# Performance work log

Measured on AMD Instinct MI355X. Metric: run time of the kernel, lower is better.

The kernel has to match this reference:

```python
import jax, jax.numpy as jnp
from jax import lax
import numpy as np


D_MODEL = 1024
BATCH = 4
SEQ = 8192
DEPTH = 2
DEC_BATCH = 1
DEC_SEQ = 16384

GRID_W = 64
HEAD_DIM = 64
NA_HEADS = 8
NA_KH_MAX = 8
NA_KW = 16
MLA_HEADS = 8
MLA_Q_RANK = 384
MLA_KV_RANK = 256
MLA_NOPE = 64
MLA_ROPE = 32
MLA_V = 64
MLA_THETA = 10000.0
GQA_Q_HEADS = 16
GQA_KV_HEADS = 4
WINDOW = 128
ROPE_THETA = 500000.0
ROT_DIM = HEAD_DIM // 4
D_FF = 2816
CONV_W = 3
BLOCK_Q = 128
ALPHA = (2 * DEPTH) ** 0.25
BETA = (8 * DEPTH) ** -0.25
NORM_EPS = 1e-5
NA_WIDTH = NA_HEADS * HEAD_DIM
L0_IN = 3 * NA_WIDTH + MLA_Q_RANK + MLA_KV_RANK + MLA_ROPE
L1_IN = (GQA_Q_HEADS + 2 * GQA_KV_HEADS) * HEAD_DIM


def layer_norm(x, g, b):
    xf = x.astype(jnp.float32)
    mu = jnp.mean(xf, axis=-1, keepdims=True)
    xc = xf - mu
    var = jnp.mean(xc * xc, axis=-1, keepdims=True)
    y = xc * lax.rsqrt(var + NORM_EPS)
    return (y * g.astype(jnp.float32) + b.astype(jnp.float32)).astype(x.dtype)


def rms_norm(x, g):
    xf = x.astype(jnp.float32)
    y = xf * lax.rsqrt(jnp.mean(xf * xf, axis=-1, keepdims=True) + NORM_EPS)
    return (y * g.astype(jnp.float32)).astype(x.dtype)


def rope(x, theta, rot_dim):
    S = x.shape[1]
    half = rot_dim // 2
    inv = 1.0 / (theta ** (jnp.arange(0, rot_dim, 2, dtype=jnp.float32) / rot_dim))
    ang = jnp.arange(S, dtype=jnp.float32)[:, None] * inv[None, :]
    cos = jnp.cos(ang)[None, :, None, :]
    sin = jnp.sin(ang)[None, :, None, :]
    xr = x[..., :rot_dim].astype(jnp.float32)
    x1, x2 = xr[..., :half], xr[..., half:]
    rot = jnp.concatenate([x1 * cos - x2 * sin, x2 * cos + x1 * sin], axis=-1)
    return jnp.concatenate([rot.astype(x.dtype), x[..., rot_dim:]], axis=-1)


def neighbourhood_attention(q, k, v, rpb):
    B, S, H, dh = q.shape
    rows = S // GRID_W
    kh = min(NA_KH_MAX, rows)
    n = kh * NA_KW
    col = jnp.arange(GRID_W)
    cs = jnp.clip(col - NA_KW // 2, 0, GRID_W - NA_KW)
    key_cols = cs[:, None] + jnp.arange(NA_KW)[None, :]
    dc = jnp.broadcast_to((key_cols - col[:, None])[:, None, :], (GRID_W, kh, NA_KW))
    scale = dh ** -0.5

    def one_row(args):
        q_r, r = args
        rs = jnp.clip(r - kh // 2, 0, rows - kh)
        key_rows = rs + jnp.arange(kh)
        idx = (key_rows[None, :, None] * GRID_W + key_cols[:, None, :]).reshape(GRID_W, n)
        dr = jnp.broadcast_to((key_rows - r)[None, :, None], (GRID_W, kh, NA_KW))
        bias = rpb[:, dr + NA_KH_MAX - 1, dc + NA_KW - 1].reshape(H, GRID_W, n)
        k_g = k[:, idx]
        v_g = v[:, idx]
        s = jnp.einsum('bqhd,bqnhd->bhqn', q_r, k_g).astype(jnp.float32) * scale
        s = s + bias.astype(jnp.float32)[None]
        p = jax.nn.softmax(s, axis=-1).astype(v.dtype)
        return jnp.einsum('bhqn,bqnhd->bqhd', p, v_g)

    q_rows = q.reshape(B, rows, GRID_W, H, dh).transpose(1, 0, 2, 3, 4)
    out = lax.map(one_row, (q_rows, jnp.arange(rows)))
    return out.transpose(1, 0, 2, 3, 4).reshape(B, S, H * dh)


def mla_attention(q_nope, q_rope, k_nope, k_rope, v):
    B, S, H, _ = q_nope.shape
    nb = S // BLOCK_Q
    scale = (MLA_NOPE + MLA_ROPE) ** -0.5

    def blk(args):
        qn, qr = args
        s = jnp.einsum('bqhd,bkhd->bhqk', qn, k_nope) + jnp.einsum('bqhr,bkr->bhqk', qr, k_rope)
        p = jax.nn.softmax(s.astype(jnp.float32) * scale, axis=-1).astype(v.dtype)
        return jnp.einsum('bhqk,bkhd->bqhd', p, v)

    def to_blocks(t):
        return t.reshape(B, nb, BLOCK_Q, *t.shape[2:]).swapaxes(0, 1)

    out = lax.map(blk, (to_blocks(q_nope), to_blocks(q_rope)))
    return out.swapaxes(0, 1).reshape(B, S, H * MLA_V)


def window_gqa_sink(q, k, v, sinks):
    B, S, Hq, dh = q.shape
    Hkv = k.shape[2]
    G = Hq // Hkv
    nb = S // BLOCK_Q
    pad = ((0, 0), (BLOCK_Q, BLOCK_Q), (0, 0), (0, 0))
    kp = jnp.pad(k, pad).reshape(B, nb + 2, BLOCK_Q, Hkv, dh)
    vp = jnp.pad(v, pad).reshape(B, nb + 2, BLOCK_Q, Hkv, dh)
    kb = jnp.concatenate([kp[:, :-2], kp[:, 1:-1], kp[:, 2:]], axis=2)
    vb = jnp.concatenate([vp[:, :-2], vp[:, 1:-1], vp[:, 2:]], axis=2)
    qb = q.reshape(B, nb, BLOCK_Q, Hkv, G, dh)
    s = jnp.einsum('bnqkgd,bnjkd->bnkgqj', qb, kb).astype(jnp.float32) * (dh ** -0.5)
    blk = jnp.arange(nb)[:, None, None]
    qpos = blk * BLOCK_Q + jnp.arange(BLOCK_Q)[None, :, None]
    kpos = (blk - 1) * BLOCK_Q + jnp.arange(3 * BLOCK_Q)[None, None, :]
    valid = (jnp.abs(qpos - kpos) <= WINDOW) & (kpos >= 0) & (kpos < S)
    s = jnp.where(valid[None, :, None, None], s, -jnp.inf)
    sink = sinks.astype(jnp.float32).reshape(1, 1, Hkv, G, 1, 1)
    m = jnp.maximum(jnp.max(s, axis=-1, keepdims=True), sink)
    p = jnp.exp(s - m)
    p = (p / (jnp.sum(p, axis=-1, keepdims=True) + jnp.exp(sink - m))).astype(v.dtype)
    out = jnp.einsum('bnkgqj,bnjkd->bnqkgd', p, vb)
    return out.reshape(B, S, Hq * dh)


def even_layer(x, w_in, rpb, g_qn, w_q_up, g_kvn, w_kv_up, w_out, ln_g, ln_b):
    B, S, _ = x.shape
    h = x @ w_in
    sizes = [NA_WIDTH, NA_WIDTH, NA_WIDTH, MLA_Q_RANK, MLA_KV_RANK]
    splits = [int(c) for c in np.cumsum(sizes)]
    qa, ka, va, q_lat, kv_lat, k_r = jnp.split(h, splits, axis=-1)
    shp = (B, S, NA_HEADS, HEAD_DIM)
    a_out = neighbourhood_attention(qa.reshape(shp), ka.reshape(shp), va.reshape(shp), rpb)
    qm = (rms_norm(q_lat, g_qn) @ w_q_up).reshape(B, S, MLA_HEADS, MLA_NOPE + MLA_ROPE)
    q_nope = qm[..., :MLA_NOPE]
    q_rope = rope(qm[..., MLA_NOPE:], MLA_THETA, MLA_ROPE)
    kvm = (rms_norm(kv_lat, g_kvn) @ w_kv_up).reshape(B, S, MLA_HEADS, MLA_NOPE + MLA_V)
    k_nope, v_m = kvm[..., :MLA_NOPE], kvm[..., MLA_NOPE:]
    k_rope = rope(k_r[:, :, None, :], MLA_THETA, MLA_ROPE)[:, :, 0]
    b_out = mla_attention(q_nope, q_rope, k_nope, k_rope, v_m)
    mix = jnp.concatenate([a_out, b_out], axis=-1) @ w_out
    return layer_norm(ALPHA * x + mix, ln_g, ln_b)


def odd_layer(x, w_in, sinks, w_out, ln_g, ln_b):
    B, S, _ = x.shape
    h = x @ w_in
    qw = GQA_Q_HEADS * HEAD_DIM
    kw = GQA_KV_HEADS * HEAD_DIM
    q, k, v = jnp.split(h, [qw, qw + kw], axis=-1)
    q = rope(q.reshape(B, S, GQA_Q_HEADS, HEAD_DIM), ROPE_THETA, ROT_DIM)
    k = rope(k.reshape(B, S, GQA_KV_HEADS, HEAD_DIM), ROPE_THETA, ROT_DIM)
    v = v.reshape(B, S, GQA_KV_HEADS, HEAD_DIM)
    mix = window_gqa_sink(q, k, v, sinks) @ w_out
    return layer_norm(ALPHA * x + mix, ln_g, ln_b)


def channel_block(x, w_up, conv_w, conv_b, w_down, ln_g, ln_b):
    S = x.shape[1]
    h = x @ w_up
    hp = jnp.pad(h, ((0, 0), (CONV_W // 2, CONV_W // 2), (0, 0)))
    h = sum(hp[:, j:j + S] * conv_w[j] for j in range(CONV_W)) + conv_b
    gate, val = jnp.split(h, 2, axis=-1)
    y = (jax.nn.gelu(gate, approximate=False) * val) @ w_down
    return layer_norm(ALPHA * x + y, ln_g, ln_b)


def encoder(x, even_params, odd_params, ffn_params):
    for layer in range(DEPTH):
        if layer % 2 == 0:
            x = even_layer(x, *even_params)
        else:
            x = odd_layer(x, *odd_params)
        x = channel_block(x, *ffn_params[layer])
    return x


def setup_inputs(seed: int = 0) -> dict:
    key = jax.random.key(seed)
    ks = iter(jax.random.split(key, 40))

    def nrm(shape, scale):
        return jax.random.normal(next(ks), shape, jnp.float32) * scale

    def gain(n):
        return 1.0 + nrm((n,), 0.01)

    d = D_MODEL
    inp = {}
    inp['x_prompt'] = nrm((BATCH, SEQ, d), 1.0)
    inp['x_sample'] = nrm((DEC_BATCH, DEC_SEQ, d), 1.0)
    inp['l0_w_in'] = nrm((d, L0_IN), d ** -0.5)
    inp['l0_rpb'] = nrm((NA_HEADS, 2 * NA_KH_MAX - 1, 2 * NA_KW - 1), 0.1)
    inp['l0_g_q_norm'] = gain(MLA_Q_RANK)
    inp['l0_w_q_up'] = nrm((MLA_Q_RANK, MLA_HEADS * (MLA_NOPE + MLA_ROPE)), MLA_Q_RANK ** -0.5)
    inp['l0_g_kv_norm'] = gain(MLA_KV_RANK)
    inp['l0_w_kv_up'] = nrm((MLA_KV_RANK, MLA_HEADS * (MLA_NOPE + MLA_V)), MLA_KV_RANK ** -0.5)
    inp['l0_w_out'] = nrm((NA_WIDTH + MLA_HEADS * MLA_V, d), BETA * (NA_WIDTH + MLA_HEADS * MLA_V) ** -0.5)
    inp['l0_ln1_g'] = gain(d)
    inp['l0_ln1_b'] = nrm((d,), 0.01)
    inp['l0_ffn_w_up'] = nrm((d, 2 * D_FF), d ** -0.5)
    inp['l0_ffn_conv_w'] = nrm((CONV_W, 2 * D_FF), CONV_W ** -0.5)
    inp['l0_ffn_conv_b'] = nrm((2 * D_FF,), 0.01)
    inp['l0_ffn_w_down'] = nrm((D_FF, d), BETA * D_FF ** -0.5)
    inp['l0_ln2_g'] = gain(d)
    inp['l0_ln2_b'] = nrm((d,), 0.01)
    inp['l1_w_in'] = nrm((d, L1_IN), d ** -0.5)
    inp['l1_sinks'] = nrm((GQA_Q_HEADS,), 1.0)
    inp['l1_w_out'] = nrm((GQA_Q_HEADS * HEAD_DIM, d), BETA * (GQA_Q_HEADS * HEAD_DIM) ** -0.5)
    inp['l1_ln1_g'] = gain(d)
    inp['l1_ln1_b'] = nrm((d,), 0.01)
    inp['l1_ffn_w_up'] = nrm((d, 2 * D_FF), d ** -0.5)
    inp['l1_ffn_conv_w'] = nrm((CONV_W, 2 * D_FF), CONV_W ** -0.5)
    inp['l1_ffn_conv_b'] = nrm((2 * D_FF,), 0.01)
    inp['l1_ffn_w_down'] = nrm((D_FF, d), BETA * D_FF ** -0.5)
    inp['l1_ln2_g'] = gain(d)
    inp['l1_ln2_b'] = nrm((d,), 0.01)
    return inp


def reference(x_prompt, x_sample,
              l0_w_in, l0_rpb, l0_g_q_norm, l0_w_q_up, l0_g_kv_norm, l0_w_kv_up, l0_w_out,
              l0_ln1_g, l0_ln1_b, l0_ffn_w_up, l0_ffn_conv_w, l0_ffn_conv_b, l0_ffn_w_down,
              l0_ln2_g, l0_ln2_b,
              l1_w_in, l1_sinks, l1_w_out, l1_ln1_g, l1_ln1_b,
              l1_ffn_w_up, l1_ffn_conv_w, l1_ffn_conv_b, l1_ffn_w_down, l1_ln2_g, l1_ln2_b):
    even_params = (l0_w_in, l0_rpb, l0_g_q_norm, l0_w_q_up, l0_g_kv_norm, l0_w_kv_up,
                   l0_w_out, l0_ln1_g, l0_ln1_b)
    odd_params = (l1_w_in, l1_sinks, l1_w_out, l1_ln1_g, l1_ln1_b)
    ffn_params = [
        (l0_ffn_w_up, l0_ffn_conv_w, l0_ffn_conv_b, l0_ffn_w_down, l0_ln2_g, l0_ln2_b),
        (l1_ffn_w_up, l1_ffn_conv_w, l1_ffn_conv_b, l1_ffn_w_down, l1_ln2_g, l1_ln2_b),
    ]
    y_prompt = encoder(x_prompt, even_params, odd_params, ffn_params)
    y_sample = encoder(x_sample, even_params, odd_params, ffn_params)
    return (y_prompt, y_sample)
```

## Files before the change

kernel.hip:

```cpp
#include <hip/hip_runtime.h>
#include <hip/hip_cooperative_groups.h>
#include <cstdio>
namespace cg = cooperative_groups;

#ifndef PROBE_MASK
#define PROBE_MASK 0x0
#endif
#ifndef PROBE_SYNCS
#define PROBE_SYNCS 0
#endif
#ifndef MEGA
#define MEGA 1
#endif

typedef _Float16 hf;
typedef _Float16 h8 __attribute__((ext_vector_type(8)));
typedef _Float16 h4 __attribute__((ext_vector_type(4)));
typedef float f4 __attribute__((ext_vector_type(4)));
typedef float f16v __attribute__((ext_vector_type(16)));
#define MFMA32(a, b, c) __builtin_amdgcn_mfma_f32_32x32x16_f16((a), (b), (c), 0, 0, 0)
#define MFMA16(a, b, c) __builtin_amdgcn_mfma_f32_16x16x32_f16((a), (b), (c), 0, 0, 0)
#define DI __device__ __forceinline__
#define LAS __attribute__((address_space(3)))

constexpr int NT = 512;
constexpr int T = 49152;
constexpr int TP = 32768;
constexpr int DM = 1024;
constexpr int DFF = 2816;
constexpr float LOG2E = 1.4426950408889634f;
constexpr float ALPHA = 1.4142135623730951f;
constexpr float EPS = 1e-5f;
constexpr float NEG_BIG = -1e30f;

constexpr size_t SZ_WIN0 = (size_t)2304 * 1024 * 2, SZ_WQUP = (size_t)768 * 384 * 2, SZ_WKVUP = (size_t)1024 * 256 * 2,
                 SZ_WOUT = (size_t)1024 * 1024 * 2, SZ_WUP = (size_t)5632 * 1024 * 2, SZ_WDN = (size_t)1024 * 2816 * 2,
                 SZ_WIN1 = (size_t)1536 * 1024 * 2;
constexpr size_t OFF_WIN0 = 0, OFF_WQUP = OFF_WIN0 + SZ_WIN0, OFF_WKVUP = OFF_WQUP + SZ_WQUP, OFF_WOUT0 = OFF_WKVUP + SZ_WKVUP,
                 OFF_WUP0 = OFF_WOUT0 + SZ_WOUT, OFF_WDN0 = OFF_WUP0 + SZ_WUP, OFF_WIN1 = OFF_WDN0 + SZ_WDN, OFF_WOUT1 = OFF_WIN1 + SZ_WIN1,
                 OFF_WUP1 = OFF_WOUT1 + SZ_WOUT, OFF_WDN1 = OFF_WUP1 + SZ_WUP, OFF_ROPEM = OFF_WDN1 + SZ_WDN;
constexpr size_t SZ_ROPEM = (size_t)16384 * 16 * 4 * 2, SZ_ROPEG = (size_t)16384 * 8 * 4 * 2;
constexpr size_t OFF_ROPEG = OFF_ROPEM + SZ_ROPEM, OFF_SS = OFF_ROPEG + SZ_ROPEG, SZ_SS = (size_t)T * 8 * 4;
constexpr size_t OFF_R1 = OFF_SS + SZ_SS, SZ_R1 = (size_t)T * 1024 * 2;
constexpr size_t OFF_R2 = OFF_R1 + SZ_R1, SZ_R2 = (size_t)T * 1024 * 2;
constexpr size_t OFF_R3 = OFF_R2 + SZ_R2, SZ_R3 = (size_t)T * 2816 * 2;
constexpr size_t OFF_BAR = OFF_R3 + SZ_R3;
constexpr size_t WS_END = OFF_BAR + 16384;
constexpr size_t OFF_XH = OFF_R1, OFF_QM = OFF_R1;
constexpr size_t OFF_AO = OFF_R2, OFF_QL = OFF_R2, OFF_KVL = OFF_R2 + (size_t)T * 384 * 2;
constexpr size_t OFF_U = OFF_R3;
constexpr size_t OFF_QA = OFF_R3, OFF_KA = OFF_QA + (size_t)T * 512 * 2, OFF_VAT = OFF_KA + (size_t)T * 512 * 2, OFF_KN = OFF_VAT + (size_t)T * 512 * 2,
                 OFF_VMT = OFF_KN + (size_t)T * 512 * 2, OFF_KR = OFF_VMT + (size_t)T * 512 * 2;
constexpr size_t OFF_Q1 = OFF_R3, OFF_K1 = OFF_Q1 + (size_t)T * 1024 * 2, OFF_V1T = OFF_K1 + (size_t)T * 256 * 2;
static_assert(OFF_KR + (size_t)T * 32 * 2 <= WS_END, "L0 attention buffers overflow R3");
static_assert(OFF_V1T + (size_t)T * 256 * 2 <= WS_END, "L1 attention buffers overflow R3");

constexpr int CST = 132;
constexpr int LDS_BYTES = 256 * CST * 4;
constexpr int SWA_TILE = 64 * 72 * 2 + 64 * 68 * 2;
constexpr int LDS_ST = 8 * SWA_TILE;
constexpr int LDS_TOTAL = LDS_ST + 16;

static_assert(LDS_ST >= LDS_BYTES, "barrier words must sit behind every phase's LDS image");
struct Params {
    const float* in[28];
    float* out;
    char* ws;
};

DI void seq_of(int t, int& s0, int& L) { if (t < TP) { s0 = t & ~8191; L = 8192; } else { s0 = TP; L = 16384; } }
DI const float* xrow(const Params& p, int t) { return t < TP ? p.in[0] + (size_t)t * DM : p.in[1] + (size_t)(t - TP) * DM; }
DI h8 cvt8(f4 a, f4 b, float s) { h8 v; v[0] = (hf)(a[0] * s); v[1] = (hf)(a[1] * s); v[2] = (hf)(a[2] * s); v[3] = (hf)(a[3] * s); v[4] = (hf)(b[0] * s); v[5] = (hf)(b[1] * s); v[6] = (hf)(b[2] * s); v[7] = (hf)(b[3] * s); return v; }
DI int tid_opaque() { int t = threadIdx.x; asm volatile("" : "+v"(t)); return t; }
DI float wave_sum(float v) { v += __shfl_xor(v, 32); v += __shfl_xor(v, 16); v += __shfl_xor(v, 8); v += __shfl_xor(v, 4); v += __shfl_xor(v, 2); v += __shfl_xor(v, 1); return v; }

DI void prep_weight(const float* __restrict__ src, const float* __restrict__ g, hf* __restrict__ dst, int K, int Nsrc, int Npad, int mode, char* smem) {
    hf* tl = (hf*)smem;
    const int tid = tid_opaque(), nn = tid & 63, kq = tid >> 6, on = tid >> 3, oc = tid & 7;
    const int ntn = Npad >> 6, ntk = K >> 6;
    for (int tile = blockIdx.x; tile < ntn * ntk; tile += gridDim.x) {
        const int tn = tile % ntn, tk = tile / ntn, n0 = tn * 64, k0 = tk * 64;
        int c0 = n0;
        if (mode == 1) { const int t = n0 >> 7; c0 = (n0 & 64) ? (DFF + t * 64) : (t * 64); }
        const int col = c0 + nn;
        __syncthreads();
#pragma unroll
        for (int r = 0; r < 8; ++r) {
            const int kk = kq + 8 * r;
            float x = 0.f;
            if (col < Nsrc) { x = src[(size_t)(k0 + kk) * Nsrc + col]; if (g) x *= g[k0 + kk]; }
            tl[nn * 72 + kk] = (hf)x;
        }
        __syncthreads();
        *(h8*)(dst + (size_t)(n0 + on) * K + k0 + oc * 8) = *(const h8*)(tl + on * 72 + oc * 8);
    }
}

__device__ void phase_prep(const Params& p, char* smem) {
    const long gtid = (long)blockIdx.x * NT + tid_opaque(), gs = (long)gridDim.x * NT;
    char* ws = p.ws;
    prep_weight(p.in[2], nullptr, (hf*)(ws + OFF_WIN0), 1024, 2208, 2304, 0, smem);
    prep_weight(p.in[5], p.in[4], (hf*)(ws + OFF_WQUP), 384, 768, 768, 0, smem);
    prep_weight(p.in[7], p.in[6], (hf*)(ws + OFF_WKVUP), 256, 1024, 1024, 0, smem);
    prep_weight(p.in[8], nullptr, (hf*)(ws + OFF_WOUT0), 1024, 1024, 1024, 0, smem);
    prep_weight(p.in[11], nullptr, (hf*)(ws + OFF_WUP0), 1024, 5632, 5632, 1, smem);
    prep_weight(p.in[14], nullptr, (hf*)(ws + OFF_WDN0), 2816, 1024, 1024, 0, smem);
    prep_weight(p.in[17], nullptr, (hf*)(ws + OFF_WIN1), 1024, 1536, 1536, 0, smem);
    prep_weight(p.in[19], nullptr, (hf*)(ws + OFF_WOUT1), 1024, 1024, 1024, 0, smem);
    prep_weight(p.in[22], nullptr, (hf*)(ws + OFF_WUP1), 1024, 5632, 5632, 1, smem);
    prep_weight(p.in[25], nullptr, (hf*)(ws + OFF_WDN1), 2816, 1024, 1024, 0, smem);
    hf* xh = (hf*)(ws + OFF_XH);
    for (long idx = gtid; idx < (long)T * 128; idx += gs) {
        const int t = (int)(idx >> 7), c = (int)(idx & 127) * 8;
        const float* xr = xrow(p, t) + c;
        const f4 a = *(const f4*)xr, b = *(const f4*)(xr + 4);
        *(h8*)(xh + (size_t)t * DM + c) = cvt8(a, b, 1.f);
    }
    float* rm = (float*)(ws + OFF_ROPEM); float* rg = (float*)(ws + OFF_ROPEG);
    for (long idx = gtid; idx < 16384L * 24; idx += gs) {
        const int pos = (int)(idx / 24), i = (int)(idx % 24);
        double inv;
        if (i < 16) inv = exp2(-(double)i / 16.0 * 13.287712379549449);
        else inv = exp2(-(double)(i - 16) / 8.0 * 18.931568569324174);
        const float angf = (float)pos * (float)inv;
        const double ang = (double)angf;
        const float c = (float)cos(ang), s = (float)sin(ang);
        if (i < 16) { rm[(size_t)pos * 32 + i] = c; rm[(size_t)pos * 32 + 16 + i] = s; }
        else { rg[(size_t)pos * 16 + (i - 16)] = c; rg[(size_t)pos * 16 + 8 + (i - 16)] = s; }
    }
}

constexpr int HTB = 128 * 64 * 2;
DI int lds_byte(int r, int c) { const int st = (r >> 4) * 2 + (c >> 5), rr = r & 15, cc = c & 31, ob = rr * 64 + cc * 2; return st * 1024 + (ob ^ (((ob >> 9) & 1) << 5)); }
DI void stage_rc(int b, int& R, int& C) { const int st = b / 1024, sb = b % 1024, swz = sb ^ (((sb >> 9) & 1) << 5); R = (st >> 1) * 16 + swz / 64; C = (st & 1) * 32 + (swz % 64) / 2; }

DI void tile_coords(int L, int nM, int nN, int& pm, int& pn) {
    const int nwg = nM * nN;
    int wgid = L; { const int q = nwg / 8, r = nwg % 8, xcd = wgid % 8, off = wgid / 8; wgid = (xcd < r ? xcd * (q + 1) : r * (q + 1) + (xcd - r) * q) + off; }
    const int nig = 8 * nN, gid = wgid / nig, fm = gid * 8, gsz = (nM - fm) < 8 ? (nM - fm) : 8;
    pm = fm + ((wgid % nig) % gsz); pn = (wgid % nig) / gsz;
}

DI void gemm256(const hf* __restrict__ A, int lda, int arow0, const hf* __restrict__ Bt, int K, int bcol, LAS char* lds, f4 (&acc)[2][2][4][2]) {
    const int tid = tid_opaque(), wid = __builtin_amdgcn_readfirstlane(tid >> 6), lane = tid & 63, wr = wid >> 2, wc = wid & 3, fr = lane & 15, fq = lane >> 4;
// ... 254 lines not shown
    hf* Q1 = (hf*)(ws + OFF_Q1); hf* K1 = (hf*)(ws + OFF_K1); hf* V1t = (hf*)(ws + OFF_V1T);
    const float* rg = (const float*)(ws + OFF_ROPEG);
    const int tid = tid_opaque(), cc = tid & 15, rb = tid >> 4;
    if (tn >= 10) { store_transposed<128, false>(C, 0, V1t + (size_t)(tn - 10) * 128 * T, m0); return; }
    int s0, L; seq_of(m0, s0, L);
    const int cw8 = cc & 7;
    hf* dst = tn < 8 ? Q1 : K1; const int ld = tn < 8 ? 1024 : 256, cbase = (tn < 8 ? tn : tn - 8) * 128;
    const float scale = tn < 8 ? 0.125f * LOG2E : 1.f;
#pragma unroll
    for (int i = 0; i < 8; ++i) {
        const int r = rb + 32 * i, t = m0 + r, pos = t - s0;
        f4 a, b; ld8(C, r, 8 * cc, a, b);
        if (cw8 < 2) {
            f4 pa, pb;
            if (cw8 == 0) ld8(C, r, 8 * cc + 8, pa, pb); else ld8(C, r, 8 * cc - 8, pa, pb);
            const float* cs = rg + (size_t)pos * 16;
            const float sg = cw8 == 0 ? -1.f : 1.f;
#pragma unroll
            for (int j = 0; j < 4; ++j) {
                a[j] = a[j] * cs[j] + sg * pa[j] * cs[8 + j];
                b[j] = b[j] * cs[4 + j] + sg * pb[j] * cs[12 + j];
            }
        }
        *(h8*)(dst + (size_t)t * ld + cbase + 8 * cc) = cvt8(a, b, scale);
    }
}

enum { G_IN0 = 0, G_UP = 1, G_RES_IN = 2, G_RES = 3, G_FFN = 4, G_IN1 = 5 };
template <int KIND, int HALF_> DI void run_epi(const Params& p, float* C, int m0, int pn, bool second, int s0, int L, int pos0, const float* cw, const float* cb) {
    const int tn = pn * 2 + HALF_;
    if (KIND == G_IN0) epi_in0(p, C, m0, tn);
    else if (KIND == G_UP) { if (!second) epi_qup(p, C, m0, tn); else epi_kvup(p, C, m0, tn); }
    else if (KIND == G_RES_IN) epi_res(p, C, m0, tn, true);
    else if (KIND == G_RES) epi_res(p, C, m0, tn, false);
    else if (KIND == G_FFN) epi_ffn(p, C, s0, L, pos0, tn, cw, cb);
    else epi_in1(p, C, m0, tn);
}
template <int KIND>
__device__ void phase_gemm(const Params& p, char* smem, const hf* A, int K, const hf* W, int nN, const float* cw, const float* cb) {
    LAS char* lds = (LAS char*)smem;
    float* C = (float*)smem;
    const int nM = KIND == G_FFN ? 197 : 192;
    const int ntile = KIND == G_UP ? 192 * 7 : nM * nN;
    for (int Lx = blockIdx.x; Lx < ntile; Lx += gridDim.x) {
        int pm, pn; const hf* Ax = A; const hf* Wx = W; int Kx = K; bool second = false;
        if (KIND == G_UP) {
            if (Lx < 192 * 3) tile_coords(Lx, 192, 3, pm, pn);
            else { tile_coords(Lx - 192 * 3, 192, 4, pm, pn); second = true; Ax = (const hf*)(p.ws + OFF_KVL); Wx = (const hf*)(p.ws + OFF_WKVUP); Kx = 256; }
        } else tile_coords(Lx, nM, nN, pm, pn);
        int arow0 = pm * 256, s0 = 0, L = 0, pos0 = 0;
        if (KIND == G_FFN) {
            int ti;
            if (pm < 132) { s0 = (pm / 33) * 8192; L = 8192; ti = pm % 33; } else { s0 = TP; L = 16384; ti = pm - 132; }
            pos0 = 254 * ti - 1; arow0 = s0 + pos0;
        }
        f4 acc[2][2][4][2];
        gemm256(Ax, Kx, arow0, Wx, Kx, pn * 256, lds, acc);
        const int m0 = pm * 256;
        stage_half<0>(acc, C);
        run_epi<KIND, 0>(p, C, m0, pn, second, s0, L, pos0, cw, cb);
        stage_half<1>(acc, C);
        run_epi<KIND, 1>(p, C, m0, pn, second, s0, L, pos0, cw, cb);
    }
}

enum { AT_MLA = 0, AT_NA = 1, AT_SWA = 2 };
struct AttnArgs {
    const hf* Q; int qs;
    const hf* K; int ks;
    const hf* Kx;
    const hf* Vt;
    hf* O;
    int t0;
    int kt0;
    int nkt;
    int R0, rows, kr0;
    int qpos0, kpos0; float sink;
};

template <int DQK, int MODE>
DI void attn_item(const AttnArgs& a, char* smem) {
    constexpr int KST = DQK + 8, VST = 68, KCH = 64 * DQK / 8;
    constexpr int NKC = (KCH + NT - 1) / NT;
    hf* Ks = (hf*)smem;
    hf* Vs = Ks + 64 * KST;
    const float* biasL = (const float*)(smem + 24576);
    const int tid = tid_opaque(), lane = tid & 63, wave = tid >> 6, ql = lane & 31, h = lane >> 5;
    const int qrow = 32 * wave + ql;
    h8 qf[DQK / 16];
    {
        const hf* qp = a.Q + (size_t)(a.t0 + qrow) * a.qs + 8 * h;
#pragma unroll
        for (int s = 0; s < DQK / 16; ++s) qf[s] = *(const h8*)(qp + 16 * s);
    }
    float m = NEG_BIG, l = 0.f;
    if (MODE == AT_SWA) { m = a.sink; l = (h == 0) ? 1.f : 0.f; }
    f16v o[2];
#pragma unroll
    for (int e = 0; e < 16; ++e) { o[0][e] = 0.f; o[1][e] = 0.f; }
    int qr = 0, qc = 0, rsq = 0, csq = 0;
    if (MODE == AT_NA) {
        qr = a.R0 + (qrow >> 6); qc = qrow & 63;
        rsq = qr - 4; rsq = rsq < 0 ? 0 : (rsq > a.rows - 8 ? a.rows - 8 : rsq);
        csq = qc - 8; csq = csq < 0 ? 0 : (csq > 48 ? 48 : csq);
    }
    const int pq = a.qpos0 + qrow;
    const int pqw = a.qpos0 + 32 * wave;
    h8 rk[NKC], rv;
    auto load_tile = [&](int kt) {
        const int tok0 = a.kt0 + 64 * kt;
#pragma unroll
        for (int i = 0; i < NKC; ++i) {
            const int c = tid + NT * i, row = c / (DQK / 8), kc = c % (DQK / 8);
            if (c < KCH) {
                if (MODE == AT_MLA && kc >= 8) rk[i] = *(const h8*)(a.Kx + (size_t)(tok0 + row) * 32 + (kc - 8) * 8);
                else rk[i] = *(const h8*)(a.K + (size_t)(tok0 + row) * a.ks + kc * 8);
            }
        }
        { const int d = tid >> 3, kc = tid & 7; rv = *(const h8*)(a.Vt + (size_t)d * T + tok0 + kc * 8); }
    };
    load_tile(0);
    for (int kt = 0; kt < a.nkt; ++kt) {
        __syncthreads();
#pragma unroll
        for (int i = 0; i < NKC; ++i) {
            const int c = tid + NT * i, row = c / (DQK / 8), kc = c % (DQK / 8);
            if (c < KCH) *(h8*)(Ks + row * KST + kc * 8) = rk[i];
        }
        {
            const int d = tid >> 3, kc = tid & 7;
            h4 lo, hi; lo[0] = rv[0]; lo[1] = rv[1]; lo[2] = rv[2]; lo[3] = rv[3]; hi[0] = rv[4]; hi[1] = rv[5]; hi[2] = rv[6]; hi[3] = rv[7];
            *(h4*)(Vs + d * VST + kc * 8) = lo; *(h4*)(Vs + d * VST + kc * 8 + 4) = hi;
        }
        __syncthreads();
        if (kt + 1 < a.nkt) load_tile(kt + 1);
        bool active = true;
        if (MODE == AT_NA) { const int kr = a.kr0 + kt; active = (kr >= rsq) && (kr < rsq + 8); }
        if (MODE == AT_SWA) { const int pk0 = a.kpos0 + 64 * kt; active = (pk0 <= pqw + 31 + 128) && (pk0 + 63 >= pqw - 128); }
        if (active) {
            f16v x[2];
#pragma unroll
            for (int i = 0; i < 2; ++i) {
#pragma unroll
                for (int e = 0; e < 16; ++e) x[i][e] = 0.f;
                const hf* kp = Ks + (32 * i + ql) * KST + 8 * h;
#pragma unroll
                for (int s = 0; s < DQK / 16; ++s) { const h8 kf = *(const h8*)(kp + 16 * s); x[i] = MFMA32(kf, qf[s], x[i]); }
            }
            if (MODE == AT_NA) {
                const int kr = a.kr0 + kt;
                const int brow = (kr - qr + 7) * 31;
#pragma unroll
                for (int i = 0; i < 2; ++i)
#pragma unroll
                    for (int e = 0; e < 16; ++e) {
                        const int kcol = 32 * i + (e & 3) + 8 * (e >> 2) + 4 * h;
                        const bool v = (kcol >= csq) && (kcol < csq + 16);
                        const int bi = v ? (brow + kcol - qc + 15) : 0;
                        const float bb = biasL[bi];
                        x[i][e] = v ? (x[i][e] + bb) : NEG_BIG;
                    }
            } else if (MODE == AT_SWA) {
                const int pk0 = a.kpos0 + 64 * kt;
#pragma unroll
                for (int i = 0; i < 2; ++i)
#pragma unroll
                    for (int e = 0; e < 16; ++e) {
                        const int pk = pk0 + 32 * i + (e & 3) + 8 * (e >> 2) + 4 * h;
                        const int dd = pq - pk;
                        const bool v = (dd <= 128) && (dd >= -128);
                        x[i][e] = v ? x[i][e] : NEG_BIG;
                    }
            }
            float mx = x[0][0];
#pragma unroll
            for (int e = 1; e < 16; ++e) mx = fmaxf(mx, x[0][e]);
#pragma unroll
            for (int e = 0; e < 16; ++e) mx = fmaxf(mx, x[1][e]);
            mx = fmaxf(mx, __shfl_xor(mx, 32));
            const float mnew = fmaxf(m, mx);
            const float alpha = __builtin_amdgcn_exp2f(m - mnew);
            m = mnew;
            float ps = 0.f;
#pragma unroll
            for (int i = 0; i < 2; ++i)
#pragma unroll
                for (int e = 0; e < 16; ++e) { const float pv = __builtin_amdgcn_exp2f(x[i][e] - mnew); x[i][e] = pv; ps += pv; }
            l = l * alpha + ps;
#pragma unroll
            for (int e = 0; e < 16; ++e) { o[0][e] *= alpha; o[1][e] *= alpha; }
#pragma unroll
            for (int i = 0; i < 2; ++i)
#pragma unroll
                for (int sp = 0; sp < 2; ++sp) {
                    h8 pf;
#pragma unroll
                    for (int j = 0; j < 8; ++j) pf[j] = (hf)x[i][8 * sp + j];
#pragma unroll
                    for (int dt = 0; dt < 2; ++dt) {
                        const hf* vp = Vs + (32 * dt + ql) * VST + 32 * i + 16 * sp + 4 * h;
                        const h4 v0 = *(const h4*)vp, v1 = *(const h4*)(vp + 8);
                        h8 vf; vf[0] = v0[0]; vf[1] = v0[1]; vf[2] = v0[2]; vf[3] = v0[3]; vf[4] = v1[0]; vf[5] = v1[1]; vf[6] = v1[2]; vf[7] = v1[3];
                        o[dt] = MFMA32(vf, pf, o[dt]);
                    }
                }
        }
    }
    l += __shfl_xor(l, 32);
    const float inv = 1.f / l;
    hf* op = a.O + (size_t)(a.t0 + qrow) * 1024;
#pragma unroll
    for (int dt = 0; dt < 2; ++dt)
#pragma unroll
        for (int g = 0; g < 4; ++g) {
            h4 v; v[0] = (hf)(o[dt][4 * g] * inv); v[1] = (hf)(o[dt][4 * g + 1] * inv); v[2] = (hf)(o[dt][4 * g + 2] * inv); v[3] = (hf)(o[dt][4 * g + 3] * inv);
            *(h4*)(op + 32 * dt + 8 * g + 4 * h) = v;
        }
}


#define SBAR __builtin_amdgcn_sched_barrier(0)
DI void mla_item(const AttnArgs& a, char* smem) {
    constexpr int KROWB = 208, VROWB = 144;
    constexpr int KSLOT = 64 * KROWB, VSLOT = 64 * VROWB, SLOT = KSLOT + VSLOT, NST = 5, DUMP = NST * SLOT;
    LAS char* lds = (LAS char*)smem;
    const int tid = tid_opaque(), lane = tid & 63, wid = __builtin_amdgcn_readfirstlane(tid >> 6), ql = lane & 31, h = lane >> 5;
    const int qrow = 32 * wid + ql;
    h8 qf[6];
    {
        const hf* qp = a.Q + (size_t)(a.t0 + qrow) * a.qs + 8 * h;
#pragma unroll
        for (int s = 0; s < 6; ++s) qf[s] = *(const h8*)(qp + 16 * s);
    }
    float mref = 0.f, l = 0.f;
    f16v o0, o1;
#pragma unroll
    for (int e = 0; e < 16; ++e) { o0[e] = 0.f; o1[e] = 0.f; }
    const hf *kq0, *kq1, *vq0, *vq1; int kst0, kst1;
    {
        int row = tid / 13, kc = tid % 13; if (kc == 12) kc = 0;
        if (kc < 8) { kq0 = a.K + (size_t)row * a.ks + kc * 8; kst0 = a.ks; } else { kq0 = a.Kx + (size_t)row * 32 + (kc - 8) * 8; kst0 = 32; }
        const int p1 = tid + NT < 832 ? tid + NT : tid;
        row = p1 / 13; kc = p1 % 13; if (kc == 12) kc = 0;
        if (kc < 8) { kq1 = a.K + (size_t)row * a.ks + kc * 8; kst1 = a.ks; } else { kq1 = a.Kx + (size_t)row * 32 + (kc - 8) * 8; kst1 = 32; }
        int d = tid / 9, c = tid % 9; if (c == 8) c = 0;
        vq0 = a.Vt + (size_t)d * T + c * 8;
        const int p2 = tid + NT < 576 ? tid + NT : tid;
        d = p2 / 9; c = p2 % 9; if (c == 8) c = 0;
        vq1 = a.Vt + (size_t)d * T + c * 8;
    }
    const unsigned k1dst = wid < 5 ? (unsigned)(8192 + wid * 1024) : 0xffffffffu, v1dst = wid < 1 ? (unsigned)(KSLOT + 8192 + wid * 1024) : 0xffffffffu;
    auto issue = [&](int kt) {
        const int ktc = kt < a.nkt ? kt : a.nkt - 1;
        const size_t tok0 = (size_t)(a.kt0 + 64 * ktc);
        const unsigned sb = (unsigned)((kt % NST) * SLOT), dump = (unsigned)(DUMP + wid * 1024);
        __builtin_amdgcn_global_load_lds((const unsigned*)(kq0 + tok0 * kst0), (LAS unsigned*)(lds + sb + wid * 1024), 16, 0, 0);
        __builtin_amdgcn_global_load_lds((const unsigned*)(kq1 + tok0 * kst1), (LAS unsigned*)(lds + (k1dst != 0xffffffffu ? sb + k1dst : dump)), 16, 0, 0);
        __builtin_amdgcn_global_load_lds((const unsigned*)(vq0 + tok0), (LAS unsigned*)(lds + sb + KSLOT + wid * 1024), 16, 0, 0);
        __builtin_amdgcn_global_load_lds((const unsigned*)(vq1 + tok0), (LAS unsigned*)(lds + (v1dst != 0xffffffffu ? sb + v1dst : dump)), 16, 0, 0);
    };
    asm volatile("s_waitcnt vmcnt(0)" ::: "memory");
    __syncthreads();
    issue(0); issue(1); issue(2); issue(3);
    asm volatile("s_waitcnt vmcnt(8)" ::: "memory");
    __builtin_amdgcn_s_barrier();
    asm volatile("" ::: "memory");
    const int koff = ql * KROWB + 16 * h, voff = KSLOT + ql * VROWB + 8 * h;
#define KFR(slot, i, s) (*(const LAS h8*)(lds + (slot) * SLOT + koff + (i) * 32 * KROWB + 32 * (s)))
#define VLD(dst, slot, dt, i, sp) { const LAS char* vp_ = lds + (slot) * SLOT + voff + (dt) * 32 * VROWB + 64 * (i) + 32 * (sp); const h4 v0_ = *(const LAS h4*)vp_, v1_ = *(const LAS h4*)(vp_ + 16); \
        dst[0] = v0_[0]; dst[1] = v0_[1]; dst[2] = v0_[2]; dst[3] = v0_[3]; dst[4] = v1_[0]; dst[5] = v1_[1]; dst[6] = v1_[2]; dst[7] = v1_[3]; }
#define EX2(x, e, P, j) { const float p0_ = __builtin_amdgcn_exp2f(x[e]); const float p1_ = __builtin_amdgcn_exp2f(x[(e) + 1]); psA += p0_; psB += p1_; P[j] = (hf)p0_; P[(j) + 1] = (hf)p1_; }
    f16v xc0, xc1, xn0, xn1;
    {
#pragma unroll
        for (int e = 0; e < 16; ++e) { xc0[e] = 0.f; xc1[e] = 0.f; }
#pragma unroll
        for (int s = 0; s < 6; ++s) { const h8 kf = KFR(0, 0, s); xc0 = MFMA32(kf, qf[s], xc0); }
#pragma unroll
        for (int s = 0; s < 6; ++s) { const h8 kf = KFR(0, 1, s); xc1 = MFMA32(kf, qf[s], xc1); }
    }
    float tmax;
    {
        float mx = xc0[0];
#pragma unroll
        for (int e = 1; e < 16; ++e) mx = fmaxf(mx, xc0[e]);
#pragma unroll
        for (int e = 0; e < 16; ++e) mx = fmaxf(mx, xc1[e]);
        mx = fmaxf(mx, __shfl_xor(mx, 32));
        mref = mx;
// ... 159 lines not shown
            for (int e = 0; e < 16; ++e) mx = fmaxf(mx, xA1[e]);
            mx = fmaxf(mx, __shfl_xor(mx, 32));
            const float mn = fmaxf(mA, mx); alA = __builtin_amdgcn_exp2f(mA - mn); mA = mn;
            float ps = 0.f;
#pragma unroll
            for (int e = 0; e < 16; ++e) { const float p0 = __builtin_amdgcn_exp2f(xA0[e] - mn); xA0[e] = p0; const float p1 = __builtin_amdgcn_exp2f(xA1[e] - mn); xA1[e] = p1; ps += p0 + p1; }
            lA = lA * alA + ps;
#pragma unroll
            for (int e = 0; e < 16; ++e) { oA0[e] *= alA; oA1[e] *= alA; }
        }
        {
            float mx = xB0[0];
#pragma unroll
            for (int e = 1; e < 16; ++e) mx = fmaxf(mx, xB0[e]);
#pragma unroll
            for (int e = 0; e < 16; ++e) mx = fmaxf(mx, xB1[e]);
            mx = fmaxf(mx, __shfl_xor(mx, 32));
            const float mn = fmaxf(mB, mx); alB = __builtin_amdgcn_exp2f(mB - mn); mB = mn;
            float ps = 0.f;
#pragma unroll
            for (int e = 0; e < 16; ++e) { const float p0 = __builtin_amdgcn_exp2f(xB0[e] - mn); xB0[e] = p0; const float p1 = __builtin_amdgcn_exp2f(xB1[e] - mn); xB1[e] = p1; ps += p0 + p1; }
            lB = lB * alB + ps;
#pragma unroll
            for (int e = 0; e < 16; ++e) { oB0[e] *= alB; oB1[e] *= alB; }
        }
#pragma unroll
        for (int i = 0; i < 2; ++i)
#pragma unroll
            for (int sp = 0; sp < 2; ++sp) {
                h8 pA, pB;
#pragma unroll
                for (int j = 0; j < 8; ++j) { pA[j] = (hf)(i == 0 ? xA0[8 * sp + j] : xA1[8 * sp + j]); pB[j] = (hf)(i == 0 ? xB0[8 * sp + j] : xB1[8 * sp + j]); }
#pragma unroll
                for (int dt = 0; dt < 2; ++dt) {
                    const LAS char* vp = vb + dt * 32 * VROWB + 64 * i + 32 * sp;
                    const h4 v0 = *(const LAS h4*)vp, v1 = *(const LAS h4*)(vp + 16);
                    h8 vf; vf[0] = v0[0]; vf[1] = v0[1]; vf[2] = v0[2]; vf[3] = v0[3]; vf[4] = v1[0]; vf[5] = v1[1]; vf[6] = v1[2]; vf[7] = v1[3];
                    if (dt == 0) { oA0 = MFMA32(vf, pA, oA0); oB0 = MFMA32(vf, pB, oB0); } else { oA1 = MFMA32(vf, pA, oA1); oB1 = MFMA32(vf, pB, oB1); }
                }
            }
        asm volatile("s_waitcnt vmcnt(12)" ::: "memory");
        __builtin_amdgcn_s_barrier();
        asm volatile("" ::: "memory");
        cb = cb == NST - 1 ? 0 : cb + 1;
    }
    asm volatile("s_waitcnt vmcnt(0)" ::: "memory");
    lA += __shfl_xor(lA, 32); lB += __shfl_xor(lB, 32);
    const float ia = 1.f / lA, ib = 1.f / lB;
    hf* opA = a.O + (size_t)(a.t0 + rowA) * 1024; hf* opB = opA + (size_t)32 * 1024;
#pragma unroll
    for (int g = 0; g < 4; ++g) {
        h4 v;
        v[0] = (hf)(oA0[4 * g] * ia); v[1] = (hf)(oA0[4 * g + 1] * ia); v[2] = (hf)(oA0[4 * g + 2] * ia); v[3] = (hf)(oA0[4 * g + 3] * ia); *(h4*)(opA + 8 * g + 4 * h) = v;
        v[0] = (hf)(oA1[4 * g] * ia); v[1] = (hf)(oA1[4 * g + 1] * ia); v[2] = (hf)(oA1[4 * g + 2] * ia); v[3] = (hf)(oA1[4 * g + 3] * ia); *(h4*)(opA + 32 + 8 * g + 4 * h) = v;
        v[0] = (hf)(oB0[4 * g] * ib); v[1] = (hf)(oB0[4 * g + 1] * ib); v[2] = (hf)(oB0[4 * g + 2] * ib); v[3] = (hf)(oB0[4 * g + 3] * ib); *(h4*)(opB + 8 * g + 4 * h) = v;
        v[0] = (hf)(oB1[4 * g] * ib); v[1] = (hf)(oB1[4 * g + 1] * ib); v[2] = (hf)(oB1[4 * g + 2] * ib); v[3] = (hf)(oB1[4 * g + 3] * ib); *(h4*)(opB + 32 + 8 * g + 4 * h) = v;
    }
}

__device__ void phase_attn0(const Params& p, char* smem) {
    char* ws = p.ws;
    const int tid = tid_opaque();
    for (int it = blockIdx.x; it < 768 + 1536; it += gridDim.x) {
        AttnArgs a{};
        a.O = (hf*)(ws + OFF_AO);
        if (it < 768) {
            int head, s0, L, t0;
            if (it < 512) { const int u = (it & 7) + 8 * (it >> 7), qb = (it >> 3) & 15; const int sq = u >> 3; head = u & 7; s0 = sq * 8192; L = 8192; t0 = s0 + qb * 512; }
            else { const int j = it - 512; head = j & 7; s0 = TP; L = 16384; t0 = s0 + (j >> 3) * 512; }
            a.Q = (const hf*)p.out + head * 96; a.qs = 768;
            a.K = (const hf*)(ws + OFF_KN) + head * 64; a.ks = 512;
            a.Kx = (const hf*)(ws + OFF_KR);
            a.Vt = (const hf*)(ws + OFF_VMT) + (size_t)head * 64 * T;
            a.O += 512 + head * 64;
            a.t0 = t0; a.kt0 = s0; a.nkt = L / 64;
            mla_item64(a, smem);
        } else {
            const int i2 = it - 768, head = i2 & 7, qblk = i2 >> 3, t0 = qblk * 256;
            int s0, L; seq_of(t0, s0, L);
            const int rows = L / 64, R0 = (t0 - s0) / 64;
            int rs0 = R0 - 4; rs0 = rs0 < 0 ? 0 : (rs0 > rows - 8 ? rows - 8 : rs0);
            int rs1 = R0 + 3 - 4; rs1 = rs1 < 0 ? 0 : (rs1 > rows - 8 ? rows - 8 : rs1);
            __syncthreads();
            float* biasL = (float*)(smem + 24576);
            for (int i = tid; i < 465; i += NT) biasL[i] = p.in[3][head * 465 + i] * LOG2E;
            a.Q = (const hf*)(ws + OFF_QA) + head * 64; a.qs = 512;
            a.K = (const hf*)(ws + OFF_KA) + head * 64; a.ks = 512;
            a.Vt = (const hf*)(ws + OFF_VAT) + (size_t)head * 64 * T;
            a.O += head * 64;
            a.t0 = t0; a.kt0 = s0 + 64 * rs0; a.nkt = rs1 + 8 - rs0;
            a.R0 = R0; a.rows = rows; a.kr0 = rs0;
            attn_item<64, AT_NA>(a, smem);
        }
    }
}

DI void swa_stage(const AttnArgs& a, char* smem) {
    constexpr int KST = 72, VST = 68;
    const int tid = tid_opaque(), krow = tid >> 3, kkc = tid & 7;
    const hf* kbase = a.K + (size_t)(a.kt0 + krow) * a.ks + kkc * 8;
    const hf* vbase = a.Vt + (size_t)krow * T + a.kt0 + kkc * 8;
    h8 rk[8], rv[8];
#pragma unroll
    for (int kt = 0; kt < 8; ++kt) if (kt < a.nkt) { rk[kt] = *(const h8*)(kbase + (size_t)(64 * kt) * a.ks); rv[kt] = *(const h8*)(vbase + 64 * kt); }
    __syncthreads();
#pragma unroll
    for (int kt = 0; kt < 8; ++kt) if (kt < a.nkt) {
        hf* Ks = (hf*)(smem + kt * SWA_TILE); hf* Vs = Ks + 64 * KST;
        *(h8*)(Ks + krow * KST + kkc * 8) = rk[kt];
        h4 lo, hi; lo[0] = rv[kt][0]; lo[1] = rv[kt][1]; lo[2] = rv[kt][2]; lo[3] = rv[kt][3]; hi[0] = rv[kt][4]; hi[1] = rv[kt][5]; hi[2] = rv[kt][6]; hi[3] = rv[kt][7];
        *(h4*)(Vs + krow * VST + kkc * 8) = lo; *(h4*)(Vs + krow * VST + kkc * 8 + 4) = hi;
    }
    __syncthreads();
}
DI void swa_pair(const AttnArgs& a, const hf* QB, hf* OB, float sinkB, char* smem) {
    constexpr int KST = 72, VST = 68;
    const int tid = tid_opaque(), lane = tid & 63, wave = tid >> 6, ql = lane & 31, h = lane >> 5;
    const int qrow = 32 * wave + ql;
    h8 qa[4], qb[4];
    {
        const hf* pa = a.Q + (size_t)(a.t0 + qrow) * a.qs + 8 * h; const hf* pb = QB + (size_t)(a.t0 + qrow) * a.qs + 8 * h;
#pragma unroll
        for (int s = 0; s < 4; ++s) { qa[s] = *(const h8*)(pa + 16 * s); qb[s] = *(const h8*)(pb + 16 * s); }
    }
    float mA = a.sink, mB = sinkB, lA = (h == 0) ? 1.f : 0.f, lB = lA;
    f16v oA0, oA1, oB0, oB1;
#pragma unroll
    for (int e = 0; e < 16; ++e) { oA0[e] = 0.f; oA1[e] = 0.f; oB0[e] = 0.f; oB1[e] = 0.f; }
    const int pq = a.qpos0 + qrow, pqw = a.qpos0 + 32 * wave;
    for (int kt = 0; kt < a.nkt; ++kt) {
        const hf* Ks = (const hf*)(smem + kt * SWA_TILE);
        const hf* Vs = Ks + 64 * KST;
        const int pk0 = a.kpos0 + 64 * kt;
        if ((pk0 <= pqw + 31 + 128) && (pk0 + 63 >= pqw - 128)) {
            f16v xA0, xA1, xB0, xB1;
#pragma unroll
            for (int e = 0; e < 16; ++e) { xA0[e] = 0.f; xA1[e] = 0.f; xB0[e] = 0.f; xB1[e] = 0.f; }
            const hf* kp = Ks + ql * KST + 8 * h;
#pragma unroll
            for (int s = 0; s < 4; ++s) {
                const h8 k0 = *(const h8*)(kp + 16 * s), k1 = *(const h8*)(kp + 32 * KST + 16 * s);
                xA0 = MFMA32(k0, qa[s], xA0); xB0 = MFMA32(k0, qb[s], xB0);
                xA1 = MFMA32(k1, qa[s], xA1); xB1 = MFMA32(k1, qb[s], xB1);
            }
            if (!((pk0 >= pqw + 31 - 128) && (pk0 + 63 <= pqw + 128))) {
                const int base = pk0 + 4 * h - pq + 128;
#pragma unroll
                for (int e = 0; e < 16; ++e) {
                    const unsigned t0 = (unsigned)(base + (e & 3) + 8 * (e >> 2)), t1 = t0 + 32u;
                    if (t0 > 256u) { xA0[e] = NEG_BIG; xB0[e] = NEG_BIG; }
                    if (t1 > 256u) { xA1[e] = NEG_BIG; xB1[e] = NEG_BIG; }
                }
            }
            float mxa = xA0[0], mxb = xB0[0];
#pragma unroll
            for (int e = 1; e < 16; ++e) { mxa = fmaxf(mxa, xA0[e]); mxb = fmaxf(mxb, xB0[e]); }
#pragma unroll
            for (int e = 0; e < 16; ++e) { mxa = fmaxf(mxa, xA1[e]); mxb = fmaxf(mxb, xB1[e]); }
            const float pa_ = __shfl_xor(mxa, 32), pb_ = __shfl_xor(mxb, 32);
            const float mna = fmaxf(mA, fmaxf(mxa, pa_)), mnb = fmaxf(mB, fmaxf(mxb, pb_));
            const float alA = __builtin_amdgcn_exp2f(mA - mna), alB = __builtin_amdgcn_exp2f(mB - mnb); mA = mna; mB = mnb;
            float psa = 0.f, psb = 0.f;
#pragma unroll
            for (int e = 0; e < 16; ++e) {
                const float p0 = __builtin_amdgcn_exp2f(xA0[e] - mna), q0 = __builtin_amdgcn_exp2f(xB0[e] - mnb), p1 = __builtin_amdgcn_exp2f(xA1[e] - mna), q1 = __builtin_amdgcn_exp2f(xB1[e] - mnb);
                xA0[e] = p0; xB0[e] = q0; xA1[e] = p1; xB1[e] = q1; psa += p0 + p1; psb += q0 + q1;
            }
// ... 214 lines not shown
```

Measured before the change: 5.044 ms.

## Batch neighbourhood-attention K/V tile loads eight at a time into LDS

The NA attention item used to stage one 64-key K/V tile per iteration with register prefetch, paying two block barriers per tile. It now issues global loads for up to eight tiles at once, writes them into eight LDS slots, and computes over all of them between a single pair of barriers. This raises memory-level parallelism and cuts barrier count. The cost is more registers and a larger LDS footprint, since the bias table moves past the tile region and adds 1872 bytes, which may lower occupancy. The loads are no longer overlapped with compute inside a batch.

New measurement: 5.041 ms. Within noise of the previous version (-0.1%).

```diff
diff --git a/kernel.hip b/kernel.hip
--- a/kernel.hip
+++ b/kernel.hip
@@ -59,7 +59,8 @@
 constexpr int LDS_BYTES = 256 * CST * 4;
 constexpr int SWA_TILE = 64 * 72 * 2 + 64 * 68 * 2;
 constexpr int LDS_ST = 8 * SWA_TILE;
-constexpr int LDS_TOTAL = LDS_ST + 16;
+constexpr int LDS_NAB = LDS_ST + 16;
+constexpr int LDS_TOTAL = LDS_NAB + 1872;
 
 static_assert(LDS_ST >= LDS_BYTES, "barrier words must sit behind every phase's LDS image");
 struct Params {
@@ -480,9 +481,7 @@
 DI void attn_item(const AttnArgs& a, char* smem) {
     constexpr int KST = DQK + 8, VST = 68, KCH = 64 * DQK / 8;
     constexpr int NKC = (KCH + NT - 1) / NT;
-    hf* Ks = (hf*)smem;
-    hf* Vs = Ks + 64 * KST;
-    const float* biasL = (const float*)(smem + 24576);
+    const float* biasL = (const float*)(smem + LDS_NAB);
     const int tid = tid_opaque(), lane = tid & 63, wave = tid >> 6, ql = lane & 31, h = lane >> 5;
     const int qrow = 32 * wave + ql;
     h8 qf[DQK / 16];
@@ -504,34 +503,28 @@
     }
     const int pq = a.qpos0 + qrow;
     const int pqw = a.qpos0 + 32 * wave;
-    h8 rk[NKC], rv;
-    auto load_tile = [&](int kt) {
-        const int tok0 = a.kt0 + 64 * kt;
-#pragma unroll
-        for (int i = 0; i < NKC; ++i) {
-            const int c = tid + NT * i, row = c / (DQK / 8), kc = c % (DQK / 8);
-            if (c < KCH) {
-                if (MODE == AT_MLA && kc >= 8) rk[i] = *(const h8*)(a.Kx + (size_t)(tok0 + row) * 32 + (kc - 8) * 8);
-                else rk[i] = *(const h8*)(a.K + (size_t)(tok0 + row) * a.ks + kc * 8);
-            }
-        }
-        { const int d = tid >> 3, kc = tid & 7; rv = *(const h8*)(a.Vt + (size_t)d * T + tok0 + kc * 8); }
-    };
-    load_tile(0);
-    for (int kt = 0; kt < a.nkt; ++kt) {
+    const int krow = tid >> 3, kkc = tid & 7;
+    const hf* kbase = a.K + (size_t)(a.kt0 + krow) * a.ks + kkc * 8;
+    const hf* vbase = a.Vt + (size_t)krow * T + a.kt0 + kkc * 8;
+    for (int kb0 = 0; kb0 < a.nkt; kb0 += 8) {
+      {
+        h8 rk[8], rv[8];
+#pragma unroll
+        for (int j = 0; j < 8; ++j) if (kb0 + j < a.nkt) { rk[j] = *(const h8*)(kbase + (size_t)(64 * (kb0 + j)) * a.ks); rv[j] = *(const h8*)(vbase + 64 * (kb0 + j)); }
         __syncthreads();
 #pragma unroll
-        for (int i = 0; i < NKC; ++i) {
-            const int c = tid + NT * i, row = c / (DQK / 8), kc = c % (DQK / 8);
-            if (c < KCH) *(h8*)(Ks + row * KST + kc * 8) = rk[i];
-        }
-        {
-            const int d = tid >> 3, kc = tid & 7;
-            h4 lo, hi; lo[0] = rv[0]; lo[1] = rv[1]; lo[2] = rv[2]; lo[3] = rv[3]; hi[0] = rv[4]; hi[1] = rv[5]; hi[2] = rv[6]; hi[3] = rv[7];
-            *(h4*)(Vs + d * VST + kc * 8) = lo; *(h4*)(Vs + d * VST + kc * 8 + 4) = hi;
+        for (int j = 0; j < 8; ++j) if (kb0 + j < a.nkt) {
+            hf* Kw = (hf*)(smem + j * SWA_TILE); hf* Vw = Kw + 64 * KST;
+            *(h8*)(Kw + krow * KST + kkc * 8) = rk[j];
+            h4 lo, hi; lo[0] = rv[j][0]; lo[1] = rv[j][1]; lo[2] = rv[j][2]; lo[3] = rv[j][3]; hi[0] = rv[j][4]; hi[1] = rv[j][5]; hi[2] = rv[j][6]; hi[3] = rv[j][7];
+            *(h4*)(Vw + krow * VST + kkc * 8) = lo; *(h4*)(Vw + krow * VST + kkc * 8 + 4) = hi;
         }
         __syncthreads();
-        if (kt + 1 < a.nkt) load_tile(kt + 1);
+      }
+      const int kend = kb0 + 8 < a.nkt ? kb0 + 8 : a.nkt;
+      for (int kt = kb0; kt < kend; ++kt) {
+        const hf* Ks = (const hf*)(smem + (kt - kb0) * SWA_TILE);
+        const hf* Vs = Ks + 64 * KST;
         bool active = true;
         if (MODE == AT_NA) { const int kr = a.kr0 + kt; active = (kr >= rsq) && (kr < rsq + 8); }
         if (MODE == AT_SWA) { const int pk0 = a.kpos0 + 64 * kt; active = (pk0 <= pqw + 31 + 128) && (pk0 + 63 >= pqw - 128); }
@@ -603,6 +596,7 @@
                     }
                 }
         }
+      }
     }
     l += __shfl_xor(l, 32);
     const float inv = 1.f / l;
@@ -928,7 +922,7 @@
             int rs0 = R0 - 4; rs0 = rs0 < 0 ? 0 : (rs0 > rows - 8 ? rows - 8 : rs0);
             int rs1 = R0 + 3 - 4; rs1 = rs1 < 0 ? 0 : (rs1 > rows - 8 ? rows - 8 : rs1);
             __syncthreads();
-            float* biasL = (float*)(smem + 24576);
+            float* biasL = (float*)(smem + LDS_NAB);
             for (int i = tid; i < 465; i += NT) biasL[i] = p.in[3][head * 465 + i] * LOG2E;
             a.Q = (const hf*)(ws + OFF_QA) + head * 64; a.qs = 512;
             a.K = (const hf*)(ws + OFF_KA) + head * 64; a.ks = 512;
```
